# Kernel optimization log

Hardware: AMD Instinct MI355X
Metric: run time of the kernel (lower is better)

Reference implementation:

```python
"""Two layers of a causal hybrid decoder trunk with parallel head groups (Hymba-style).

Each layer:
  x -> x + W_out · concat[ A(h), B(h), C(h) ],  h = RMSNorm(x)
  x -> x + SwiGLU(RMSNorm(x))
where ONE combined input projection W_in produces every column consumed by the three mixers:
  A: chunked causal spatial-gating MLP (gMLP SGU, 128-position chunks, per-group 128x128 lower-triangular W_s)
  B: gated DeltaNet (short causal conv on q/k/v, L2-normed q/k, per-head decay, delta rule, chunked WY form)
  C: LongNet-style dilated sliding-window attention, branches (128,1),(512,4),(2048,16), keys gathered by stride,
     QK-norm, ALiBi, branch outputs combined by their softmax denominators.
Input  x: (BATCH, SEQ, D_MODEL) float32.  Output: (BATCH, SEQ, D_MODEL).
"""
import jax, jax.numpy as jnp
from jax import lax
import numpy as np

D_MODEL = 2048
BATCH = 8
SEQ = 2048
DEPTH = 2

HEAD_DIM = 128
A_GROUPS = 4
A_WIDTH = A_GROUPS * HEAD_DIM
A_CHUNK = 128
B_HEADS = 6
B_WIDTH = B_HEADS * HEAD_DIM
B_CONV = 4
B_CHUNK = 64
C_HEADS = 6
C_WIDTH = C_HEADS * HEAD_DIM
C_BRANCHES = ((128, 1), (512, 4), (2048, 16))
C_BLOCK = 128
MIX_WIDTH = A_WIDTH + B_WIDTH + C_WIDTH
FFN_HIDDEN = -(-8 * D_MODEL // (3 * 256)) * 256
IN_SIZES = (A_WIDTH, A_WIDTH,
            B_WIDTH, B_WIDTH, B_WIDTH, B_WIDTH, B_HEADS, B_HEADS,
            C_WIDTH, C_WIDTH, C_WIDTH)
IN_TOTAL = sum(IN_SIZES)
EPS = 1e-6


def rms_norm(x, g):
    xf = x.astype(jnp.float32)
    y = xf * lax.rsqrt(jnp.mean(xf * xf, axis=-1, keepdims=True) + EPS)
    return (y * g.astype(jnp.float32)).astype(x.dtype)


def l2_norm(x):
    return x * lax.rsqrt(jnp.sum(x * x, axis=-1, keepdims=True) + EPS)


def chunked_spatial_gating(u, v, sgu_g, w_s, b_s):
    bsz, s, _ = u.shape
    nc = s // A_CHUNK
    u = jax.nn.gelu(u)
    v = rms_norm(jax.nn.gelu(v).reshape(bsz, s, A_GROUPS, HEAD_DIM), sgu_g)
    v = v.reshape(bsz, nc, A_CHUNK, A_GROUPS, HEAD_DIM)
    causal = jnp.tril(jnp.ones((A_CHUNK, A_CHUNK), dtype=bool))
    w = jnp.where(causal[None], w_s, jnp.zeros_like(w_s)).astype(v.dtype)
    z = jnp.einsum('gij,bcjgd->bcigd', w, v) + b_s.T.astype(v.dtype)[None, None, :, :, None]
    return u * z.reshape(bsz, s, A_WIDTH)


def causal_depthwise_conv(x, w):
    k = w.shape[0]
    s = x.shape[1]
    xp = jnp.pad(x, ((0, 0), (k - 1, 0), (0, 0)))
    return sum(xp[:, j:j + s] * w[j].astype(x.dtype) for j in range(k))


def gated_delta_net(q, k, v, gate, beta_logit, a, conv_w, a_log, dt_bias, o_norm_g):
    bsz, s, _ = q.shape
    f32 = jnp.float32
    qkv = jax.nn.silu(causal_depthwise_conv(jnp.concatenate([q, k, v], axis=-1), conv_w))
    q, k, v = jnp.split(qkv, 3, axis=-1)
    to_heads = lambda t: t.reshape(bsz, s, B_HEADS, HEAD_DIM).transpose(0, 2, 1, 3).astype(f32)
    q = l2_norm(to_heads(q)) * (HEAD_DIM ** -0.5)
    k = l2_norm(to_heads(k))
    v = to_heads(v)
    beta = jax.nn.sigmoid(beta_logit.astype(f32)).transpose(0, 2, 1)
    g = (-jnp.exp(a_log.astype(f32))[None, None, :]
         * jax.nn.softplus(a.astype(f32) + dt_bias.astype(f32)[None, None, :])).transpose(0, 2, 1)
    nc = s // B_CHUNK
    chunk = lambda t: t.reshape(t.shape[:2] + (nc, B_CHUNK) + t.shape[3:])
    q, k, v, beta, g = map(chunk, (q, k, v, beta, g))
    g = jnp.cumsum(g, axis=-1)
    causal = jnp.tril(jnp.ones((B_CHUNK, B_CHUNK), dtype=bool))
    strict = jnp.tril(jnp.ones((B_CHUNK, B_CHUNK), dtype=bool), -1)
    gdiff = g[..., :, None] - g[..., None, :]
    decay_mat = jnp.exp(jnp.where(causal, gdiff, -jnp.inf))
    k_beta = k * beta[..., None]
    a_mat = jnp.einsum('bhnid,bhnjd->bhnij', k_beta, k) * jnp.where(strict, decay_mat, 0.0)
    m = a_mat + jnp.eye(B_CHUNK, dtype=f32)
    rhs = jnp.concatenate([v * beta[..., None], k_beta * jnp.exp(g)[..., None]], axis=-1)
    sol = lax.linalg.triangular_solve(m, rhs, left_side=True, lower=True, unit_diagonal=True)
    u_vals, w_keys = jnp.split(sol, 2, axis=-1)
    attn_intra = jnp.einsum('bhnid,bhnjd->bhnij', q, k) * decay_mat

    def step(state, xs):
        q_c, k_c, u_c, w_c, g_c, attn_c = xs
        v_new = u_c - jnp.einsum('bhik,bhkv->bhiv', w_c, state)
        o_c = (jnp.einsum('bhik,bhkv->bhiv', q_c * jnp.exp(g_c)[..., None], state)
               + jnp.einsum('bhij,bhjv->bhiv', attn_c, v_new))
        g_last = g_c[..., -1:]
        state = (state * jnp.exp(g_last)[..., None]
                 + jnp.einsum('bhik,bhiv->bhkv', k_c * jnp.exp(g_last - g_c)[..., None], v_new))
        return state, o_c

    xs = tuple(jnp.moveaxis(t, 2, 0) for t in (q, k, u_vals, w_keys, g, attn_intra))
    state0 = jnp.zeros((bsz, B_HEADS, HEAD_DIM, HEAD_DIM), f32)
    _, o = lax.scan(step, state0, xs)
    o = jnp.moveaxis(o, 0, 2).reshape(bsz, B_HEADS, s, HEAD_DIM).transpose(0, 2, 1, 3)
    gate = gate.reshape(bsz, s, B_HEADS, HEAD_DIM)
    y = rms_norm(o, o_norm_g) * jax.nn.silu(gate.astype(f32))
    return y.astype(gate.dtype).reshape(bsz, s, B_WIDTH)


def dilated_branch(q, k, v, slopes, window, dilation):
    bsz, s, h, hd = q.shape
    span = window // dilation
    seg = s // dilation
    nb = -(-seg // C_BLOCK)
    lp = nb * C_BLOCK

    def to_blocks(t):
        t = t.reshape(bsz, seg, dilation, h, hd)
        t = jnp.pad(t, ((0, 0), (0, lp - seg), (0, 0), (0, 0), (0, 0)))
        return t.reshape(bsz, nb, C_BLOCK, dilation, h, hd)

    qb, kb, vb = map(to_blocks, (q, k, v))
    prev = lambda t: jnp.pad(t, ((0, 0), (1, 0), (0, 0), (0, 0), (0, 0), (0, 0)))[:, :-1]
    kb = jnp.concatenate([prev(kb), kb], axis=2)
    vb = jnp.concatenate([prev(vb), vb], axis=2)
    scores = jnp.einsum('bnqrhd,bnkrhd->bnrhqk', qb, kb).astype(jnp.float32) * (hd ** -0.5)
    qi = jnp.arange(C_BLOCK)[:, None]
    kj = jnp.arange(2 * C_BLOCK)[None, :]
    delta = C_BLOCK + qi - kj
    in_band = (delta >= 0) & (delta <= span)
    key_exists = (jnp.arange(nb)[:, None, None] > 0) | (kj >= C_BLOCK)[None]
    mask = in_band[None] & key_exists
    bias = -slopes[:, None, None] * (delta * dilation).astype(jnp.float32)[None]
    sc = jnp.where(mask[None, :, None, None], scores + bias[None, None, None], -jnp.inf)
    mx = jnp.max(sc, axis=-1, keepdims=True)
    p = jnp.exp(sc - mx)
    den = jnp.sum(p, axis=-1, keepdims=True)
    out = jnp.einsum('bnrhqk,bnkrhd->bnqrhd', (p / den).astype(v.dtype), vb)
    lse = (mx + jnp.log(den))[..., 0]
    out = out.reshape(bsz, lp, dilation, h, hd)[:, :seg].reshape(bsz, s, h, hd)
    lse = lse.transpose(0, 1, 4, 2, 3).reshape(bsz, lp, dilation, h)[:, :seg].reshape(bsz, s, h)
    return out, lse


def dilated_attention(q, k, v, q_g, k_g, slopes):
    bsz, s, _ = q.shape
    to_heads = lambda t: t.reshape(bsz, s, C_HEADS, HEAD_DIM)
    q = rms_norm(to_heads(q), q_g)
    k = rms_norm(to_heads(k), k_g)
    v = to_heads(v)
    outs, lses = zip(*(dilated_branch(q, k, v, slopes, w, r) for (w, r) in C_BRANCHES))
    wts = jax.nn.softmax(jnp.stack(lses, axis=0), axis=0)
    out = jnp.sum(wts[..., None] * jnp.stack(outs, axis=0).astype(jnp.float32), axis=0)
    return out.astype(v.dtype).reshape(bsz, s, C_WIDTH)


def setup_inputs(seed: int = 0) -> dict:
    key = jax.random.key(seed)
    ks = jax.random.split(key, 16)
    f32 = jnp.float32
    nrm = lambda k, shape, scale: jax.random.normal(k, shape, f32) * scale
    gain = lambda k, shape: 1.0 + 0.02 * jax.random.normal(k, shape, f32)
    dt = jnp.exp(jax.random.uniform(ks[7], (DEPTH, B_HEADS), f32, np.log(1e-3), np.log(1e-1)))
    return {
        "x": jax.random.normal(ks[0], (BATCH, SEQ, D_MODEL), f32),
        "norm1_g": gain(ks[1], (DEPTH, D_MODEL)),
        "w_in": nrm(ks[2], (DEPTH, D_MODEL, IN_TOTAL), D_MODEL ** -0.5),
        "sgu_norm_g": gain(ks[3], (DEPTH, A_GROUPS, HEAD_DIM)),
        "w_spatial": nrm(ks[4], (DEPTH, A_GROUPS, A_CHUNK, A_CHUNK), A_CHUNK ** -0.5),
        "b_spatial": gain(ks[5], (DEPTH, A_GROUPS, A_CHUNK)),
        "conv_w": nrm(ks[6], (DEPTH, B_CONV, 3 * B_WIDTH), B_CONV ** -0.5),
        "a_log": jnp.log(jax.random.uniform(ks[8], (DEPTH, B_HEADS), f32, 1.0, 16.0)),
        "dt_bias": dt + jnp.log(-jnp.expm1(-dt)),
        "o_norm_g": gain(ks[9], (DEPTH, HEAD_DIM)),
        "q_norm_g": gain(ks[10], (DEPTH, HEAD_DIM)),
        "k_norm_g": gain(ks[11], (DEPTH, HEAD_DIM)),
        "w_out": nrm(ks[12], (DEPTH, MIX_WIDTH, D_MODEL), MIX_WIDTH ** -0.5),
        "norm2_g": gain(ks[13], (DEPTH, D_MODEL)),
        "w_gate_up": nrm(ks[14], (DEPTH, D_MODEL, 2 * FFN_HIDDEN), D_MODEL ** -0.5),
        "w_down": nrm(ks[15], (DEPTH, FFN_HIDDEN, D_MODEL), FFN_HIDDEN ** -0.5),
    }


def reference(x, norm1_g, w_in, sgu_norm_g, w_spatial, b_spatial, conv_w, a_log, dt_bias,
              o_norm_g, q_norm_g, k_norm_g, w_out, norm2_g, w_gate_up, w_down):
    slopes = jnp.exp2(-8.0 * (jnp.arange(C_HEADS, dtype=jnp.float32) + 1.0) / C_HEADS)
    offsets = np.cumsum(IN_SIZES)[:-1].tolist()
    for layer in range(DEPTH):
        h = rms_norm(x, norm1_g[layer])
        proj = jnp.einsum('bsd,de->bse', h, w_in[layer])
        (a_u, a_v, b_q, b_k, b_v, b_gate, b_beta, b_a, c_q, c_k, c_v) = jnp.split(proj, offsets, axis=-1)
        y_a = chunked_spatial_gating(a_u, a_v, sgu_norm_g[layer], w_spatial[layer], b_spatial[layer])
        y_b = gated_delta_net(b_q, b_k, b_v, b_gate, b_beta, b_a, conv_w[layer], a_log[layer],
                              dt_bias[layer], o_norm_g[layer])
        y_c = dilated_attention(c_q, c_k, c_v, q_norm_g[layer], k_norm_g[layer], slopes)
        mix = jnp.concatenate([y_a, y_b, y_c], axis=-1)
        x = x + jnp.einsum('bse,ed->bsd', mix, w_out[layer])
        h = rms_norm(x, norm2_g[layer])
        gt, up = jnp.split(jnp.einsum('bsd,df->bsf', h, w_gate_up[layer]), 2, axis=-1)
        x = x + jnp.einsum('bsf,fd->bsd', jax.nn.silu(gt) * up, w_down[layer])
    return x
```

## Files before the change

### kernel.hip

```cpp
#include <hip/hip_runtime.h>
#include <hip/hip_cooperative_groups.h>
#include <cstdio>
#include <cstdint>
namespace cg = cooperative_groups;
namespace pg8 {
#define PG8_LAS __attribute__((address_space(3)))
typedef unsigned short bf16_t;
typedef short bf16x8 __attribute__((ext_vector_type(8)));
typedef float f32x4 __attribute__((ext_vector_type(4)));
typedef unsigned u32x4 __attribute__((ext_vector_type(4)));
constexpr int BM = 256, BK = 64, HALF = 128, HTB = HALF * BK * 2  , STAGE_BYTES = 8 * HTB, NXCD = 8, WGM = 8;

__host__ __device__ __forceinline__ int lds_byte(int r, int c) { const int st = (r >> 4) * 2 + (c >> 5), rr = r & 15, cc = c & 31, ob = rr * 64 + cc * 2; return st * 1024 + (ob ^ (((ob >> 9) & 1) << 5)); }
__host__ __device__ __forceinline__ void stage_rc(int b, int& R, int& C) { const int st = b / 1024, sb = b % 1024, swz = sb ^ (((sb >> 9) & 1) << 5); R = (st >> 1) * 16 + swz / 64; C = (st & 1) * 32 + (swz % 64) / 2; }
__host__ __device__ __forceinline__ int perm32(int rho) { const int n = rho >> 4, i = rho & 15; return 8 * (i >> 2) + 4 * n + (i & 3); }

struct Unit { int pm, pn; };
struct Gemm { const bf16_t* A; const bf16_t* Bt; int M, N, K; };

struct StaticOrder {
    int nM, nN, nwg, G, c;
    __host__ __device__ void init(int M, int N, int G_, int c_) { nM = M / BM; nN = N / BM; nwg = nM * nN; G = G_; c = c_; }
    __host__ __device__ bool next(int i, Unit& u) const {
        const long L = (long)i * G + c; if (L >= nwg) return false;
// ... 338 lines not shown
__device__ __forceinline__ unsigned xb_add(unsigned* p, unsigned v) { return __hip_atomic_fetch_add(p, v, __ATOMIC_RELAXED, __HIP_MEMORY_SCOPE_AGENT); }
__device__ __forceinline__ unsigned xb_xcc_id() { return (unsigned)__builtin_amdgcn_s_getreg((3 << 11) | 20) & 0xFu; }
#define XB_SPIN(cond, bar) do { unsigned _sp = 0; while (cond) { __builtin_amdgcn_s_sleep(1); \
    if ((++_sp & 255u) == 0u) { if (xb_ld(&(bar)[XB_TMO])) break; if (_sp > XB_SPIN_CAP) { atomicAdd(&(bar)[XB_TMO], 1u); break; } } } } while (0)

struct XcdBarrier {
    unsigned* bar; unsigned x;
    volatile LAS unsigned* st;
};

__device__ __forceinline__ XcdBarrier xcd_barrier_post(unsigned* bar, volatile LAS unsigned* st) {
    XcdBarrier b; b.bar = bar; b.x = xb_xcc_id(); b.st = st;
    if (threadIdx.x == 0) (void)xb_add(&bar[XB_XCNT(b.x)], 1u);
    return b;
}
__device__ __forceinline__ void xcd_barrier_complete(unsigned* bar, unsigned x, unsigned& nloc, unsigned& nx) {
    const unsigned G = gridDim.x * gridDim.y * gridDim.z;
    unsigned sum, cnt, mine, sp = 0u;
    for (;;) {
        sum = 0u; cnt = 0u; mine = 0u;
#pragma unroll
        for (unsigned j = 0; j < 16; ++j) { const unsigned c = xb_ld(&bar[XB_XCNT(j)]); sum += c; cnt += (c > 0u) ? 1u : 0u; mine = (j == x) ? c : mine; }
        if (sum == G) break;
        __builtin_amdgcn_s_sleep(1);
        if ((++sp & 255u) == 0u) { if (xb_ld(&bar[XB_TMO])) break; if (sp > XB_SPIN_CAP) { atomicAdd(&bar[XB_TMO], 1u); break; } }
    }
    nloc = mine > 0u ? mine : 1u; nx = cnt > 0u ? cnt : 1u;
}

__device__ __forceinline__ void xcd_barrier(const XcdBarrier& b) {
    asm volatile("s_waitcnt vmcnt(0)" ::: "memory");
    __syncthreads();
    if (threadIdx.x == 0) {
        unsigned* bar = b.bar;
        __builtin_amdgcn_s_waitcnt(0);
        unsigned nloc = b.st[0], nx = b.st[1];
        if (nloc == 0u) { xcd_barrier_complete(bar, b.x, nloc, nx); b.st[0] = nloc; b.st[1] = nx; }
        const unsigned old = xb_add(&bar[XB_XSUB(b.x)], 1u);
        const unsigned gen = old / nloc;
        if (old + 1u == (gen + 1u) * nloc) {
            __builtin_amdgcn_fence(__ATOMIC_RELEASE, "agent");
            asm volatile("s_waitcnt vmcnt(0)" ::: "memory");
            const unsigned og = xb_add(&bar[XB_TOP], 1u);
            const unsigned tg = og / nx;
            if (og + 1u == (tg + 1u) * nx) xb_add(&bar[XB_TOPGEN], 1u);
            else XB_SPIN(xb_ld(&bar[XB_TOPGEN]) == tg, bar);
            __builtin_amdgcn_fence(__ATOMIC_ACQUIRE, "agent");
            xb_add(&bar[XB_XGEN(b.x)], 1u);
            asm volatile("s_waitcnt vmcnt(0)" ::: "memory");
        } else {
            XB_SPIN(xb_ld(&bar[XB_XGEN(b.x)]) == gen, bar);
            __builtin_amdgcn_fence(__ATOMIC_ACQUIRE, "agent");
            asm volatile("s_waitcnt vmcnt(0)" ::: "memory");
        }
    }
    __syncthreads();
}
DI void sgu_item(int item, const bf16* proj, const float* sgu_g, const float* w_s, const float* b_s, bf16* mix, LAS unsigned char* lds, int tid0) {
    const int tid = opaque(tid0);
    const int g = item & 3, c = (item >> 2) & 15, b = item >> 6;
    const size_t row0 = (size_t)b * SEQ + c * 128;
    LAS unsigned char* Vimg = lds; LAS unsigned char* Wimg = lds + 128 * 272;
    {
        const int i = tid >> 2, p = tid & 3;
        const bf16* src = proj + (row0 + i) * NPROJ + C_AV + g * 128 + p * 32;
        float y[32]; float ss = 0.f;
#pragma unroll
        for (int e = 0; e < 4; ++e) { const u32x4 raw = *(const u32x4*)(src + 8 * e); unpack8(raw, y + 8 * e); }
#pragma unroll
        for (int e = 0; e < 32; ++e) { y[e] = gelu_tanh(y[e]); ss += y[e] * y[e]; }
        ss += __shfl_xor(ss, 1); ss += __shfl_xor(ss, 2);
        const float rs = 1.0f / sqrtf(ss * (1.0f / 128.0f) + EPS);
        const float* gg = sgu_g + g * 128 + p * 32;
#pragma unroll
        for (int e = 0; e < 4; ++e) { float t[8];
#pragma unroll
            for (int k = 0; k < 8; ++k) t[k] = y[8 * e + k] * rs * gg[8 * e + k];
            *(LAS u32x4*)(Vimg + i * 272 + p * 64 + e * 16) = pack8(t); }
        const float* wsrc = w_s + ((size_t)g * 128 + i) * 128 + p * 32;
#pragma unroll
        for (int e = 0; e < 4; ++e) { const f32x4 a = *(const f32x4*)(wsrc + 8 * e), bb = *(const f32x4*)(wsrc + 8 * e + 4); float t[8];
#pragma unroll
            for (int k = 0; k < 4; ++k) { t[k] = (p * 32 + 8 * e + k <= i) ? a[k] : 0.f; t[4 + k] = (p * 32 + 8 * e + 4 + k <= i) ? bb[k] : 0.f; }
            *(LAS u32x4*)(Wimg + i * 272 + p * 64 + e * 16) = pack8(t); }
    }
    __syncthreads();
    const int w = tid >> 6, lane = tid & 63, r = lane & 15, q = lane >> 4;
    f32x4 acc[8];
#pragma unroll
    for (int dt = 0; dt < 8; ++dt) acc[dt] = (f32x4){0.f, 0.f, 0.f, 0.f};
    const int nks = (16 * (w + 1) + 31) >> 5;
    for (int ks = 0; ks < nks; ++ks) {
        const bf16x8 bfr = ld_frag(Wimg + (16 * w + r) * 272 + (32 * ks + 8 * q) * 2);
#pragma unroll
        for (int dt = 0; dt < 8; ++dt) { const LAS unsigned char* p0 = Vimg + (32 * ks + 8 * q + (r >> 2)) * 272 + (16 * dt + 4 * (r & 3)) * 2;
            acc[dt] = mfma16(tr_frag(p0, p0 + 4 * 272), bfr, acc[dt]); }
    }
    const int i = 16 * w + r; const float bsv = b_s[g * 128 + i];
    const bf16* up = proj + (row0 + i) * NPROJ + C_AU + g * 128 + 4 * q;
    bf16* op = mix + (row0 + i) * DM + g * 128 + 4 * q;
#pragma unroll
    for (int dt = 0; dt < 8; ++dt) { const u32x2 uu = *(const u32x2*)(up + 16 * dt);
        f32x4 o; o[0] = gelu_tanh(bflo(uu.x)) * (acc[dt][0] + bsv); o[1] = gelu_tanh(bfhi(uu.x)) * (acc[dt][1] + bsv); o[2] = gelu_tanh(bflo(uu.y)) * (acc[dt][2] + bsv); o[3] = gelu_tanh(bfhi(uu.y)) * (acc[dt][3] + bsv);
        *(u32x2*)(op + 16 * dt) = pack4(o); }
    __syncthreads();
}

DI void attn_item(int item, const bf16* proj, const float* qg, const float* kg, bf16* obr, float* lse, LAS unsigned char* lds, int tid0) {
    const int tid = opaque(tid0);
    const int sub = item % 48, bh = item / 48, h = bh % NH, b = bh / NH;
    int br, rr, n;
    if (sub < 16) { br = 0; rr = 0; n = sub; } else if (sub < 32) { br = 1; rr = (sub - 16) >> 2; n = (sub - 16) & 3; } else { br = 2; rr = sub - 32; n = 0; }
    const int dil = 1 << (2 * br);
    LAS unsigned char* Kimg = lds; LAS unsigned char* Vimg = lds + 256 * 272;
    const bf16* base = proj + (size_t)b * SEQ * NPROJ + h * 128;
    {
        const int piece = tid & 15;
        float kgv[8];
#pragma unroll
        for (int e = 0; e < 8; ++e) kgv[e] = kg[piece * 8 + e];
#pragma unroll 2
        for (int i = 0; i < 8; ++i) {
            const int row = (tid >> 4) + 32 * i, L = (n - 1) * 128 + row;
            u32x4 kv = {0u, 0u, 0u, 0u}, vv = {0u, 0u, 0u, 0u};
            if (L >= 0) { const bf16* p = base + (size_t)(L * dil + rr) * NPROJ + piece * 8; kv = *(const u32x4*)(p + C_CK); vv = *(const u32x4*)(p + C_CV); }
            float kf[8]; unpack8(kv, kf); float ss = 0.f;
#pragma unroll
            for (int e = 0; e < 8; ++e) ss += kf[e] * kf[e];
            ss += __shfl_xor(ss, 1); ss += __shfl_xor(ss, 2); ss += __shfl_xor(ss, 4); ss += __shfl_xor(ss, 8);
            const float rs = 1.0f / sqrtf(ss * (1.0f / 128.0f) + EPS);
#pragma unroll
            for (int e = 0; e < 8; ++e) kf[e] = kf[e] * rs * kgv[e];
            *(LAS u32x4*)(Kimg + row * 272 + piece * 16) = pack8(kf);
            *(LAS u32x4*)(Vimg + row * 272 + piece * 16) = vv;
        }
    }
    const int w = tid >> 6, lane = tid & 63, r = lane & 15, q = lane >> 4;
    const int qi = 16 * w + r, tokq = (n * 128 + qi) * dil + rr;
    bf16x8 qf[4];
    {
        const bf16* qp = base + (size_t)tokq * NPROJ + C_CQ + 8 * q;
        float qv[32]; float ss = 0.f;
#pragma unroll
        for (int s = 0; s < 4; ++s) { const u32x4 raw = *(const u32x4*)(qp + 32 * s); unpack8(raw, qv + 8 * s); }
#pragma unroll
        for (int e = 0; e < 32; ++e) ss += qv[e] * qv[e];
        ss += __shfl_xor(ss, 16); ss += __shfl_xor(ss, 32);
        const float rs = (1.0f / sqrtf(ss * (1.0f / 128.0f) + EPS)) * (0.08838834764831845f * LOG2E);
#pragma unroll
        for (int s = 0; s < 4; ++s) { float t[8];
#pragma unroll
            for (int e = 0; e < 8; ++e) t[e] = qv[8 * s + e] * rs * qg[32 * s + 8 * q + e];
            qf[s] = __builtin_bit_cast(bf16x8, pack8(t)); }
    }
    __syncthreads();
    const int kt0 = 2 * (w >> 1);
    f32x4 sc[10];
#pragma unroll
    for (int t = 0; t < 10; ++t) { f32x4 a4 = {0.f, 0.f, 0.f, 0.f};
#pragma unroll
        for (int s = 0; s < 4; ++s) a4 = mfma16(ld_frag(Kimg + (16 * (kt0 + t) + r) * 272 + (32 * s + 8 * q) * 2), qf[s], a4);
        sc[t] = a4; }
    const float sl2 = exp2f(-8.0f * (float)(h + 1) / 6.0f) * (float)dil * LOG2E;
    float mx = -INFINITY;
#pragma unroll
    for (int t = 0; t < 10; ++t)
#pragma unroll
        for (int jj = 0; jj < 4; ++jj) { const int kj = 16 * (kt0 + t) + 4 * q + jj, delta = 128 + qi - kj;
            const bool valid = (delta >= 0) && (delta <= 128) && (n > 0 || kj >= 128);
            const float v = valid ? sc[t][jj] - sl2 * (float)delta : -INFINITY; sc[t][jj] = v; mx = fmaxf(mx, v); }
    mx = fmaxf(mx, __shfl_xor(mx, 16)); mx = fmaxf(mx, __shfl_xor(mx, 32));
    float l = 0.f;
#pragma unroll
    for (int t = 0; t < 10; ++t)
#pragma unroll
        for (int jj = 0; jj < 4; ++jj) { const float p = __builtin_amdgcn_exp2f(sc[t][jj] - mx); sc[t][jj] = p; l += p; }
    l += __shfl_xor(l, 16); l += __shfl_xor(l, 32);
    bf16x8 pf[5];
#pragma unroll
    for (int pp = 0; pp < 5; ++pp) { u32x4 wv; wv.x = pk2(sc[2 * pp][0], sc[2 * pp][1]); wv.y = pk2(sc[2 * pp][2], sc[2 * pp][3]); wv.z = pk2(sc[2 * pp + 1][0], sc[2 * pp + 1][1]); wv.w = pk2(sc[2 * pp + 1][2], sc[2 * pp + 1][3]);
        pf[pp] = __builtin_bit_cast(bf16x8, wv); }
    f32x4 o[8];
#pragma unroll
    for (int dt = 0; dt < 8; ++dt) o[dt] = (f32x4){0.f, 0.f, 0.f, 0.f};
#pragma unroll
    for (int pp = 0; pp < 5; ++pp)
#pragma unroll
        for (int dt = 0; dt < 8; ++dt) { const LAS unsigned char* p0 = Vimg + (16 * (kt0 + 2 * pp) + 4 * q + (r >> 2)) * 272 + (16 * dt + 4 * (r & 3)) * 2;
            o[dt] = mfma16(tr_frag(p0, p0 + 16 * 272), pf[pp], o[dt]); }
    const float inv = 1.0f / l;
    const size_t orow = (size_t)br * M + (size_t)b * SEQ + tokq;
    bf16* op = obr + orow * 768 + h * 128 + 4 * q;
#pragma unroll
    for (int dt = 0; dt < 8; ++dt) *(u32x2*)(op + 16 * dt) = pack4(o[dt] * inv);
    if (q == 0) lse[orow * 6 + h] = (mx + __builtin_amdgcn_logf(l)) * LN2;
    __syncthreads();
}
DI void attn_combine(const bf16* obr, const float* lse, bf16* mix, int gi0, int nthreads) {
    const int gi = opaque(gi0);
    constexpr int UN = 4;
    for (int idx0 = gi; idx0 < M * 96; idx0 += nthreads * UN) {
        float l[UN][3]; u32x4 raw[UN][3]; int row[UN], c8[UN];
#pragma unroll
        for (int u = 0; u < UN; ++u) { int idx = idx0 + u * nthreads; if (idx >= M * 96) idx = M * 96 - 1; row[u] = idx / 96; c8[u] = idx % 96; const int h = c8[u] >> 4;
#pragma unroll
            for (int br = 0; br < 3; ++br) { l[u][br] = lse[((size_t)br * M + row[u]) * 6 + h]; raw[u][br] = *(const u32x4*)(obr + ((size_t)br * M + row[u]) * 768 + c8[u] * 8); } }
#pragma unroll
        for (int u = 0; u < UN; ++u) {
            const float mx = fmaxf(l[u][0], fmaxf(l[u][1], l[u][2]));
            float w0 = __expf(l[u][0] - mx), w1 = __expf(l[u][1] - mx), w2 = __expf(l[u][2] - mx); const float inv = 1.0f / (w0 + w1 + w2); w0 *= inv; w1 *= inv; w2 *= inv;
            float a[8], bq[8], cc[8]; unpack8(raw[u][0], a); unpack8(raw[u][1], bq); unpack8(raw[u][2], cc);
#pragma unroll
            for (int e = 0; e < 8; ++e) a[e] = w0 * a[e] + w1 * bq[e] + w2 * cc[e];
            if (idx0 + u * nthreads < M * 96) *(u32x4*)(mix + (size_t)row[u] * DM + 1280 + c8[u] * 8) = pack8(a);
        }
    }
}
DI void dn_conv16(const bf16* proj, int b, int tpos, int col, const float* cw, float* y) {
    float acc[16];
#pragma unroll
    for (int e = 0; e < 16; ++e) acc[e] = 0.f;
#pragma unroll
    for (int j = 0; j < 4; ++j) { const int tt = tpos - 3 + j;
        u32x4 x0 = {0u, 0u, 0u, 0u}, x1 = {0u, 0u, 0u, 0u};
        if (tt >= 0) { const bf16* p = proj + ((size_t)b * SEQ + tt) * NPROJ + col; x0 = *(const u32x4*)p; x1 = *(const u32x4*)(p + 8); }
        float xf[16]; unpack8(x0, xf); unpack8(x1, xf + 8);
        const f32x4* wp = (const f32x4*)(cw + (size_t)j * 2304);
#pragma unroll
        for (int e4 = 0; e4 < 4; ++e4) { const f32x4 wv = wp[e4];
#pragma unroll
            for (int k = 0; k < 4; ++k) acc[4 * e4 + k] += wv[k] * xf[4 * e4 + k]; } }
#pragma unroll
    for (int e = 0; e < 16; ++e) y[e] = silu_f(acc[e]);
}
DI void dn_prep_item(int item, const bf16* proj, const float* bd, const float* conv_w, const float* a_log, const float* dt_bias, unsigned char* dnall, float* gl_out, LAS unsigned char* lds, int tid0) {
    const int tid = opaque(tid0);
    const int n = item & 31, bh = item >> 5, h = bh % NH, b = bh / NH, t0 = 64 * n;
    unsigned char* dn = dnall + (size_t)item * DN_STRIDE;
    LAS unsigned char* Kimg = lds; LAS unsigned char* Qimg = lds + 17408; LAS unsigned char* KBG = lds + 34816; LAS unsigned char* VB = lds + 52224;
    LAS unsigned char* Amat = lds + 69632; LAS unsigned char* Timg = lds + 87040; LAS float* G = (LAS float*)(lds + 96256); LAS float* BETA = (LAS float*)(lds + 96512);
    const int w = tid >> 6, lane = tid & 63, r = lane & 15, q = lane >> 4;
    if (w == 0) {
        const size_t row = (size_t)b * SEQ + t0 + lane;
        const float bl = bd[row * 12 + h], av = bd[row * 12 + 6 + h];
        const float xx = av + dt_bias[h];
        const float sp = xx > 20.f ? xx : log1pf(expf(xx));
        float gs = -expf(a_log[h]) * sp;
#pragma unroll
        for (int o = 1; o < 64; o <<= 1) { const float t = __shfl_up(gs, o); if (lane >= o) gs += t; }
        G[lane] = gs; BETA[lane] = 1.0f / (1.0f + expf(-bl));
    }
    __syncthreads();
    {
        const int i = tid >> 3, p = tid & 7;
        const float gi = G[i], bi = BETA[i], eg = expf(gi);
        float y[16];
        dn_conv16(proj, b, t0 + i, C_BQ + h * 128 + 16 * p, conv_w + h * 128 + 16 * p, y);
        { float ss = 0.f;
#pragma unroll
            for (int e = 0; e < 16; ++e) ss += y[e] * y[e];
            ss += __shfl_xor(ss, 1); ss += __shfl_xor(ss, 2); ss += __shfl_xor(ss, 4);
            const float rs = (1.0f / sqrtf(ss + EPS)) * 0.08838834764831845f;
            float t[16], tg[16];
#pragma unroll
            for (int e = 0; e < 16; ++e) { t[e] = y[e] * rs; tg[e] = t[e] * eg; }
            *(LAS u32x4*)(Qimg + i * 272 + p * 32) = pack8(t); *(LAS u32x4*)(Qimg + i * 272 + p * 32 + 16) = pack8(t + 8);
            *(u32x4*)(dn + DN_QG + (i * 128 + 16 * p) * 2) = pack8(tg); *(u32x4*)(dn + DN_QG + (i * 128 + 16 * p + 8) * 2) = pack8(tg + 8); }
        dn_conv16(proj, b, t0 + i, C_BK + h * 128 + 16 * p, conv_w + 768 + h * 128 + 16 * p, y);
        { float ss = 0.f;
#pragma unroll
            for (int e = 0; e < 16; ++e) ss += y[e] * y[e];
            ss += __shfl_xor(ss, 1); ss += __shfl_xor(ss, 2); ss += __shfl_xor(ss, 4);
            const float rs = 1.0f / sqrtf(ss + EPS);
            float t[16], tg[16];
#pragma unroll
            for (int e = 0; e < 16; ++e) { t[e] = y[e] * rs; tg[e] = t[e] * (bi * eg); }
            *(LAS u32x4*)(Kimg + i * 272 + p * 32) = pack8(t); *(LAS u32x4*)(Kimg + i * 272 + p * 32 + 16) = pack8(t + 8);
            *(LAS u32x4*)(KBG + i * 272 + p * 32) = pack8(tg); *(LAS u32x4*)(KBG + i * 272 + p * 32 + 16) = pack8(tg + 8); }
        dn_conv16(proj, b, t0 + i, C_BV + h * 128 + 16 * p, conv_w + 1536 + h * 128 + 16 * p, y);
        { float t[16];
#pragma unroll
            for (int e = 0; e < 16; ++e) t[e] = y[e] * bi;
            *(LAS u32x4*)(VB + i * 272 + p * 32) = pack8(t); *(LAS u32x4*)(VB + i * 272 + p * 32 + 16) = pack8(t + 8); }
    }
    __syncthreads();
    {
        const int it = w & 3;
        const int i = 16 * it + r; const float gi = G[i], bi = BETA[i];
#pragma unroll
        for (int e = 0; e < 2; ++e) { const int jt = 2 * (w >> 2) + e;
            f32x4 kk = {0.f, 0.f, 0.f, 0.f}, qk = {0.f, 0.f, 0.f, 0.f};
#pragma unroll
            for (int s = 0; s < 4; ++s) { const bf16x8 a = ld_frag(Kimg + (16 * jt + r) * 272 + (32 * s + 8 * q) * 2);
                kk = mfma16(a, ld_frag(Kimg + (16 * it + r) * 272 + (32 * s + 8 * q) * 2), kk);
                qk = mfma16(a, ld_frag(Qimg + (16 * it + r) * 272 + (32 * s + 8 * q) * 2), qk); }
            f32x4 av, at;
#pragma unroll
            for (int jj = 0; jj < 4; ++jj) { const int j = 16 * jt + 4 * q + jj; const float dec = (j <= i) ? expf(gi - G[j]) : 0.f;
                av[jj] = (j < i) ? bi * kk[jj] * dec : 0.f; at[jj] = qk[jj] * dec; }
            *(LAS f32x4*)(Amat + i * 272 + (16 * jt + 4 * q) * 4) = av;
            *(u32x2*)(dn + DN_ATT + (i * 64 + 16 * jt + 4 * q) * 2) = pack4(at); }
    }
    __syncthreads();
#ifndef NO_TINV
    if (w == 0) {
        LAS float* Tl = (LAS float*)(lds + 96768);
#pragma unroll 1
        for (int i = 0; i < 64; ++i) {
            const LAS float* arow = (const LAS float*)(Amat + i * 272);
            float s0 = arow[lane], s1 = 0.f, s2 = 0.f, s3 = 0.f;
            int j = 0;
            for (; j + 3 < i; j += 4) { const f32x4 a4 = *(const LAS f32x4*)(arow + j);
                s0 += a4[0] * Tl[(j + 0) * 64 + lane]; s1 += a4[1] * Tl[(j + 1) * 64 + lane]; s2 += a4[2] * Tl[(j + 2) * 64 + lane]; s3 += a4[3] * Tl[(j + 3) * 64 + lane]; }
            for (; j < i; ++j) s0 += arow[j] * Tl[j * 64 + lane];
            const float t = -((s0 + s1) + (s2 + s3));
            Tl[i * 64 + lane] = t;
            *(LAS unsigned short*)(Timg + i * 144 + lane * 2) = (unsigned short)(pk2(t, 0.f) & 0xffffu);
        }
        asm volatile("s_waitcnt lgkmcnt(0)" ::: "memory");
        *(LAS unsigned short*)(Timg + lane * 144 + lane * 2) = (unsigned short)0x3F80u;
    }
#endif
    __syncthreads();
    {
        const int ct = w & 3; const float glast = G[63];
        bf16x8 tf[2];
#pragma unroll
        for (int ks = 0; ks < 2; ++ks) tf[ks] = ld_frag(Timg + (16 * ct + r) * 144 + (32 * ks + 8 * q) * 2);
        float dk4[4];
#pragma unroll
        for (int jj = 0; jj < 4; ++jj) dk4[jj] = expf(glast - G[16 * ct + 4 * q + jj]);
#pragma unroll
        for (int e = 0; e < 4; ++e) { const int dt = 4 * (w >> 2) + e;
            f32x4 au = {0.f, 0.f, 0.f, 0.f}, aw = {0.f, 0.f, 0.f, 0.f};
#pragma unroll
            for (int ks = 0; ks < 2; ++ks) { const int ro = (32 * ks + 8 * q + (r >> 2)) * 272 + (16 * dt + 4 * (r & 3)) * 2;
                au = mfma16(tf[ks], tr_frag(VB + ro, VB + ro + 4 * 272), au);
                aw = mfma16(tr_frag(KBG + ro, KBG + ro + 4 * 272), tf[ks], aw); }
            *(u32x2*)(dn + DN_UT + ((16 * dt + r) * 64 + 16 * ct + 4 * q) * 2) = pack4(au);
            *(u32x2*)(dn + DN_WK + ((16 * ct + r) * 128 + 16 * dt + 4 * q) * 2) = pack4(aw);
            const s16x4 kv = tr4(Kimg + (16 * ct + 4 * q + (r >> 2)) * 272 + (16 * dt + 4 * (r & 3)) * 2);
            f32x4 kd;
#pragma unroll
            for (int jj = 0; jj < 4; ++jj) kd[jj] = __uint_as_float(((unsigned)(unsigned short)kv[jj]) << 16) * dk4[jj];
            *(u32x2*)(dn + DN_KDT + ((16 * dt + r) * 64 + 16 * ct + 4 * q) * 2) = pack4(kd); }
        if (tid == 0) gl_out[item] = expf(glast);
    }
    __syncthreads();
}
struct ScanOps { bf16x8 wf[4], qf[4], af[2]; u32x2 uu[2]; float g; };
DI void scan_load(ScanOps& o, const unsigned char* dn, const float* gl, int ci, int ct, int dvs, int dvt0, int nt0, int r, int q) {
#pragma unroll
    for (int ks = 0; ks < 4; ++ks) { o.wf[ks] = *(const bf16x8*)(dn + DN_WK + ((16 * ct + r) * 128 + 32 * ks + 8 * q) * 2); o.qf[ks] = *(const bf16x8*)(dn + DN_QG + ((16 * ct + r) * 128 + 32 * ks + 8 * q) * 2); }
#pragma unroll
    for (int e = 0; e < 2; ++e) o.uu[e] = *(const u32x2*)(dn + DN_UT + ((dvs * 64 + 16 * (dvt0 + e) + r) * 64 + 16 * ct + 4 * q) * 2);
#pragma unroll
    for (int ks = 0; ks < 2; ++ks) o.af[ks] = *(const bf16x8*)(dn + DN_ATT + ((16 * ct + r) * 64 + 32 * ks + 8 * q) * 2);
    o.g = gl[ci];
}
DI void scan_step(const ScanOps& c, const unsigned char* dn, f32x4 (&Sacc)[4], float* op, LAS unsigned char* Simg, LAS unsigned char* VNT, int ct, int dvt0, int mt, int nt0, int r, int q) {
    f32x4 wsa[2], qsa[2];
    bf16x8 kf[4][2];
#pragma unroll
    for (int e = 0; e < 4; ++e)
#pragma unroll
        for (int ks = 0; ks < 2; ++ks) kf[e][ks] = *(const bf16x8*)(dn + DN_KDT + ((16 * (nt0 + e) + r) * 64 + 32 * ks + 8 * q) * 2);
#pragma unroll
    for (int e = 0; e < 2; ++e) { wsa[e] = (f32x4){0.f, 0.f, 0.f, 0.f}; qsa[e] = (f32x4){0.f, 0.f, 0.f, 0.f}; }
#pragma unroll
    for (int ks = 0; ks < 4; ++ks)
#pragma unroll
        for (int e = 0; e < 2; ++e) { const LAS unsigned char* p0 = Simg + (32 * ks + 8 * q + (r >> 2)) * 144 + (16 * (dvt0 + e) + 4 * (r & 3)) * 2;
            const bf16x8 sf = tr_frag(p0, p0 + 4 * 144);
            wsa[e] = mfma16(c.wf[ks], sf, wsa[e]); qsa[e] = mfma16(c.qf[ks], sf, qsa[e]); }
#pragma unroll
    for (int e = 0; e < 2; ++e) { const int dv = 16 * (dvt0 + e) + r; const u32x2 uu = c.uu[e];
        f32x4 vn; vn[0] = bflo(uu.x) - wsa[e][0]; vn[1] = bfhi(uu.x) - wsa[e][1]; vn[2] = bflo(uu.y) - wsa[e][2]; vn[3] = bfhi(uu.y) - wsa[e][3];
        *(LAS u32x2*)(VNT + dv * 144 + (16 * ct + 4 * q) * 2) = pack4(vn); }
    lds_barrier();
#pragma unroll
    for (int ks = 0; ks < 2; ++ks)
#pragma unroll
        for (int e = 0; e < 2; ++e) qsa[e] = mfma16(c.af[ks], ld_frag(VNT + (16 * (dvt0 + e) + r) * 144 + (32 * ks + 8 * q) * 2), qsa[e]);
#pragma unroll
    for (int e = 0; e < 2; ++e)
#pragma unroll
        for (int jj = 0; jj < 4; ++jj) op[(size_t)jj * 768 + 16 * (dvt0 + e)] = qsa[e][jj];
    bf16x8 af2[2];
#pragma unroll
    for (int ks = 0; ks < 2; ++ks) af2[ks] = ld_frag(VNT + (16 * mt + r) * 144 + (32 * ks + 8 * q) * 2);
#pragma unroll
    for (int e = 0; e < 4; ++e) { Sacc[e] = Sacc[e] * c.g;
#pragma unroll
        for (int ks = 0; ks < 2; ++ks) Sacc[e] = mfma16(af2[ks], kf[e][ks], Sacc[e]);
        *(LAS u32x2*)(Simg + (16 * (nt0 + e) + r) * 144 + (16 * mt + 4 * q) * 2) = pack4(Sacc[e]); }
    lds_barrier();
}
DI void dn_scan_item(int item, const unsigned char* dnall, const float* gl, float* odn, LAS unsigned char* lds, int tid0) {
    const int tid = opaque(tid0);
    const int dvs = item & 1, bh = item >> 1, h = bh % NH, b = bh / NH;
    LAS unsigned char* Simg = lds; LAS unsigned char* VNT = lds + 18432;
    for (int u = tid; u < 18432 / 16; u += NTHR) *(LAS u32x4*)(Simg + u * 16) = (u32x4){0u, 0u, 0u, 0u};
    const int w = tid >> 6, lane = tid & 63, r = lane & 15, q = lane >> 4;
    const int ct = w >> 1, dvt0 = 2 * (w & 1), mt = w & 3, nt0 = 4 * (w >> 2);
    f32x4 Sacc[4];
#pragma unroll
    for (int e = 0; e < 4; ++e) Sacc[e] = (f32x4){0.f, 0.f, 0.f, 0.f};
    const unsigned char* dn0 = dnall + (size_t)(bh * 32) * DN_STRIDE;
    float* op0 = odn + ((size_t)b * SEQ + 16 * ct + 4 * q) * 768 + h * 128 + dvs * 64 + r;
    ScanOps A, B;
    scan_load(A, dn0, gl, bh * 32, ct, dvs, dvt0, nt0, r, q);
    __syncthreads();
#pragma unroll 1
    for (int n = 0; n < 32; n += 2) {
        scan_load(B, dn0 + (size_t)(n + 1) * DN_STRIDE, gl, bh * 32 + n + 1, ct, dvs, dvt0, nt0, r, q);
        scan_step(A, dn0 + (size_t)n * DN_STRIDE, Sacc, op0 + (size_t)(64 * n) * 768, Simg, VNT, ct, dvt0, mt, nt0, r, q);
        const int n2 = (n + 2 < 32) ? n + 2 : 31;
        scan_load(A, dn0 + (size_t)n2 * DN_STRIDE, gl, bh * 32 + n2, ct, dvs, dvt0, nt0, r, q);
        scan_step(B, dn0 + (size_t)(n + 1) * DN_STRIDE, Sacc, op0 + (size_t)(64 * (n + 1)) * 768, Simg, VNT, ct, dvt0, mt, nt0, r, q);
    }
}
DI void dn_gate_phase(const float* odn, const bf16* proj, const float* ong, bf16* mix, int gw, int ngw, int lane0) {
    const int lane = opaque(lane0);
    const int sub = lane >> 4, l16 = lane & 15;
    float gv[8];
#pragma unroll
    for (int e = 0; e < 8; ++e) gv[e] = ong[l16 * 8 + e];
    constexpr int UN = 4, NIT = M * NH / 4;
    for (int it0 = gw; it0 < NIT; it0 += ngw * UN) {
        f32x4 o0[UN], o1[UN]; u32x4 graw[UN]; int row[UN], hh[UN];
#pragma unroll
        for (int u = 0; u < UN; ++u) { int it = it0 + u * ngw; if (it >= NIT) it = NIT - 1; const int idx = it * 4 + sub; row[u] = idx / NH; hh[u] = idx % NH;
            const float* op = odn + (size_t)row[u] * 768 + hh[u] * 128 + l16 * 8; o0[u] = *(const f32x4*)op; o1[u] = *(const f32x4*)(op + 4);
            graw[u] = *(const u32x4*)(proj + (size_t)row[u] * NPROJ + C_BG + hh[u] * 128 + l16 * 8); }
#pragma unroll
        for (int u = 0; u < UN; ++u) {
            float ss = (o0[u][0] * o0[u][0] + o0[u][1] * o0[u][1]) + (o0[u][2] * o0[u][2] + o0[u][3] * o0[u][3]) + (o1[u][0] * o1[u][0] + o1[u][1] * o1[u][1]) + (o1[u][2] * o1[u][2] + o1[u][3] * o1[u][3]);
            ss += __shfl_xor(ss, 1); ss += __shfl_xor(ss, 2); ss += __shfl_xor(ss, 4); ss += __shfl_xor(ss, 8);
            const float rs = 1.0f / sqrtf(ss * (1.0f / 128.0f) + EPS);
            float gt[8]; unpack8(graw[u], gt);
            float y[8];
#pragma unroll
            for (int e = 0; e < 4; ++e) { y[e] = o0[u][e] * rs * gv[e] * silu_f(gt[e]); y[4 + e] = o1[u][e] * rs * gv[4 + e] * silu_f(gt[4 + e]); }
            if (it0 + u * ngw < NIT) *(u32x4*)(mix + (size_t)row[u] * DM + 512 + hh[u] * 128 + l16 * 8) = pack8(y);
        }
    }
}

struct Args { const float* in[16]; float* out; unsigned char* ws; };
#ifndef MK_SKIP_MIX
#define MK_SKIP_MIX 0
#endif
#ifndef REP_M1
#define REP_M1 1
#endif
#ifndef REP_M2
#define REP_M2 1
#endif
#ifndef REP_G13
#define REP_G13 1
#endif
__global__ void __launch_bounds__(NTHR, 2) hybrid_fwd(Args a) {
    extern __shared__ __attribute__((aligned(16))) unsigned char lds_raw[];
    LAS unsigned char* lds = (LAS unsigned char*)lds_raw;
    cg::grid_group grid = cg::this_grid();
    volatile LAS unsigned* bst = (volatile LAS unsigned*)(lds + LDS_BYTES - 64);
    if (threadIdx.x < 2) bst[threadIdx.x] = 0u;
    __syncthreads();
    const XcdBarrier xbar = xcd_barrier_post((unsigned*)(a.ws + WS_CTL), bst);
    const int tid = threadIdx.x, lane = tid & 63, wave = __builtin_amdgcn_readfirstlane(tid >> 6);
    const int G = gridDim.x, bx = blockIdx.x, gw = bx * 8 + wave, ngw = G * 8;
    unsigned char* ws = a.ws;
    bf16* Hb = (bf16*)(ws + WS_H); bf16* PROJ = (bf16*)(ws + WS_PROJ); float* BD = (float*)(ws + WS_BD); unsigned char* DN = ws + WS_DN; float* GL = (float*)(ws + WS_GL);
    float* ODN = (float*)(ws + WS_ODN); bf16* OBR = (bf16*)(ws + WS_OBR); float* LSE = (float*)(ws + WS_LSE);
    bf16* MIX = Hb; bf16* ACT = PROJ;

#ifdef EXTRA_SYNCS
    for (int es = 0; es < EXTRA_SYNCS; ++es) xcd_barrier(xbar);
#endif
    weight_prep(a.in, ws, lds, gw, ngw, wave, lane);
    __syncthreads();
    norm_phase(a.in[I_X], a.in[I_N1G], Hb, a.in[I_WIN], BD, lds, gw, ngw, tid, lane);
    grid.sync();
#pragma unroll 1
    for (int s = 1; s < DEPTH * 9; ++s) {
        const int l = s / 9, ph = s - 9 * l;
        const unsigned char* wl = ws + WS_W + (size_t)l * SZ_WL;
        if (ph == 0) {
            norm_phase(a.out, a.in[I_N1G] + (size_t)l * DM, Hb, a.in[I_WIN] + (size_t)l * DM * IN_TOTAL, BD, lds, gw, ngw, tid, lane);
        } else if (ph == 1) {
            pg8::Gemm g{Hb, (const bf16*)wl, M, NPROJ, DM}; pg8::StaticOrder S; S.init(M, NPROJ, G, bx);
            pg8::EpiBf16<0> E{PROJ, NPROJ, nullptr, 0, 0, 1.f};
            pg8::gemm_phase<pg8::EpiBf16<0>, pg8::StaticOrder, true, true>(lds, g, S, E);
        } else if (ph == 2) {
            for (int it = bx; it < 2304 + 1536 + 512; it += G) {
                if (it < 2304) attn_item(it, PROJ, a.in[I_QNG] + l * HD, a.in[I_KNG] + l * HD, OBR, LSE, lds, tid);
                else if (it < 2304 + 1536) dn_prep_item(it - 2304, PROJ, BD, a.in[I_CONVW] + (size_t)l * 4 * 2304, a.in[I_ALOG] + l * NH, a.in[I_DTB] + l * NH, DN, GL, lds, tid);
                else sgu_item(it - 3840, PROJ, a.in[I_SGUG] + l * 512, a.in[I_WS] + (size_t)l * 4 * 128 * 128, a.in[I_BS] + l * 512, MIX, lds, tid);
            }
        } else if (ph == 3) {
            if (G > NSCAN) {
                if (bx < NSCAN) dn_scan_item(bx, DN, GL, ODN, lds, tid);
                else attn_combine(OBR, LSE, MIX, (bx - NSCAN) * NTHR + tid, (G - NSCAN) * NTHR);
            } else {
                for (int it = bx; it < NSCAN; it += G) { dn_scan_item(it, DN, GL, ODN, lds, tid); __syncthreads(); }
                attn_combine(OBR, LSE, MIX, bx * NTHR + tid, G * NTHR);
            }
        } else if (ph == 4) {
            dn_gate_phase(ODN, PROJ, a.in[I_ONG] + l * HD, MIX, gw, ngw, lane);
        } else if (ph == 5) {
            pg8::Gemm g{MIX, (const bf16*)(wl + SZ_WIN), M, DM, DM}; pg8::StaticOrder S; S.init(M, DM, G, bx);
            pg8::EpiResF32 E{(l == 0) ? a.in[I_X] : a.out, a.out, DM};
            pg8::gemm_phase<pg8::EpiResF32, pg8::StaticOrder, true, true>(lds, g, S, E);
        } else if (ph == 6) {
            norm_phase(a.out, a.in[I_N2G] + (size_t)l * DM, Hb, nullptr, nullptr, lds, gw, ngw, tid, lane);
        } else if (ph == 7) {
            pg8::Gemm g{Hb, (const bf16*)(wl + SZ_WIN + SZ_WOUT), M, 2 * FF, DM}; pg8::StaticOrder S; S.init(M, 2 * FF, G, bx);
            pg8::EpiSwiGLU E{ACT, FF};
            pg8::gemm_phase<pg8::EpiSwiGLU, pg8::StaticOrder, true, true>(lds, g, S, E);
        } else {
            pg8::Gemm g{ACT, (const bf16*)(wl + SZ_WIN + SZ_WOUT + SZ_WGU), M, DM, FF}; pg8::StaticOrder S; S.init(M, DM, G, bx);
            pg8::EpiResF32 E{a.out, a.out, DM};
            pg8::gemm_phase<pg8::EpiResF32, pg8::StaticOrder, true, true>(lds, g, S, E);
        }
        if (s + 1 < DEPTH * 9) xcd_barrier(xbar);
    }
}

extern "C" void kernel_launch(void* const* d_in, const int* in_sizes, int n_in, void* d_out, int out_size, void* d_ws, size_t ws_size, hipStream_t stream) {
    static int grid = 0;
    if (grid == 0) {
        if (n_in != 16 || in_sizes[0] != M * DM || out_size != M * DM || ws_size < WS_END) { fprintf(stderr, "kernel_launch: unexpected shapes / workspace (n_in %d, ws %zu, need %zu); nothing launched\n", n_in, ws_size, (size_t)WS_END); grid = -1; return; }
        int dev = 0, cus = 0, per_cu = 0;
        if (hipGetDevice(&dev) != hipSuccess || hipDeviceGetAttribute(&cus, hipDeviceAttributeMultiprocessorCount, dev) != hipSuccess) { grid = -1; return; }
        if (hipFuncSetAttribute((const void*)hybrid_fwd, hipFuncAttributeMaxDynamicSharedMemorySize, LDS_BYTES) != hipSuccess) { fprintf(stderr, "kernel_launch: hipFuncSetAttribute failed\n"); grid = -1; return; }
        if (hipOccupancyMaxActiveBlocksPerMultiprocessor(&per_cu, (const void*)hybrid_fwd, NTHR, LDS_BYTES) != hipSuccess || per_cu < 1) { fprintf(stderr, "kernel_launch: occupancy query says %d blocks per CU\n", per_cu); per_cu = 1; }
        (void)hipGetLastError();
        grid = cus;
    }
    if (grid < 0) return;
    if (hipMemsetAsync((char*)d_ws + WS_CTL, 0, CTL_BYTES, stream) != hipSuccess) { fprintf(stderr, "kernel_launch: memset of the barrier words failed\n"); return; }
    Args a{};
    for (int i = 0; i < 16; ++i) a.in[i] = (const float*)d_in[i];
    a.out = (float*)d_out; a.ws = (unsigned char*)d_ws;
    void* args[] = {&a};
    hipError_t e = hipLaunchCooperativeKernel((const void*)hybrid_fwd, dim3(grid), dim3(NTHR), args, LDS_BYTES, stream);
    if (e != hipSuccess) fprintf(stderr, "kernel_launch: cooperative launch failed: %s (grid %d)\n", hipGetErrorString(e), grid);
}
```

Baseline: 4.590 ms.

## Block the DeltaNet triangular inverse into two diagonal solves plus MFMA off-diagonal block

Replaces the single-wave 64-step serial forward substitution for the WY T-matrix with a block-split: two 32x32 diagonal blocks are inverted in parallel by the two half-waves of one wave, with the running row held in registers. The off-diagonal block is then formed as -T22·A21·T11 using two MFMA passes spread across four waves, while other waves zero and pack operands in parallel. This shortens the serial latency chain in dn_prep_item, at the cost of extra barriers and a bf16 rounding of the intermediate products. It also adds compile-time probe knobs (REP_MASK, M1_REP_TYPE) that repeat phases or items but are disabled by default.

Measured after the change: 4.205 ms. -8.4%, faster.

```diff
diff --git a/kernel.hip b/kernel.hip
--- a/kernel.hip
+++ b/kernel.hip
@@ -664,25 +664,54 @@
             *(u32x2*)(dn + DN_ATT + (i * 64 + 16 * jt + 4 * q) * 2) = pack4(at); }
     }
     __syncthreads();
-#ifndef NO_TINV
+    LAS unsigned char* A21img = lds + 96768; LAS unsigned char* Ximg = lds + 99328;
     if (w == 0) {
-        LAS float* Tl = (LAS float*)(lds + 96768);
-#pragma unroll 1
-        for (int i = 0; i < 64; ++i) {
-            const LAS float* arow = (const LAS float*)(Amat + i * 272);
-            float s0 = arow[lane], s1 = 0.f, s2 = 0.f, s3 = 0.f;
-            int j = 0;
-            for (; j + 3 < i; j += 4) { const f32x4 a4 = *(const LAS f32x4*)(arow + j);
-                s0 += a4[0] * Tl[(j + 0) * 64 + lane]; s1 += a4[1] * Tl[(j + 1) * 64 + lane]; s2 += a4[2] * Tl[(j + 2) * 64 + lane]; s3 += a4[3] * Tl[(j + 3) * 64 + lane]; }
-            for (; j < i; ++j) s0 += arow[j] * Tl[j * 64 + lane];
-            const float t = -((s0 + s1) + (s2 + s3));
-            Tl[i * 64 + lane] = t;
-            *(LAS unsigned short*)(Timg + i * 144 + lane * 2) = (unsigned short)(pk2(t, 0.f) & 0xffffu);
+        const int hb = lane >> 5, c = lane & 31;
+        unsigned abv = (unsigned)(size_t)(Amat + hb * (32 * 272 + 32 * 4));
+        float N[32];
+#pragma unroll
+        for (int i = 0; i < 32; ++i) {
+            const LAS unsigned char* ab = (const LAS unsigned char*)(size_t)abv;
+            float s0 = *(const LAS float*)(ab + i * 272 + c * 4), s1 = 0.f, s2 = 0.f, s3 = 0.f;
+#pragma unroll
+            for (int j4 = 0; j4 < (i + 3) / 4; ++j4) { const f32x4 a4 = *(const LAS f32x4*)(ab + i * 272 + j4 * 16);
+                if (4 * j4 + 0 < i) s0 += a4[0] * N[4 * j4 + 0];
+                if (4 * j4 + 1 < i) s1 += a4[1] * N[4 * j4 + 1];
+                if (4 * j4 + 2 < i) s2 += a4[2] * N[4 * j4 + 2];
+                if (4 * j4 + 3 < i) s3 += a4[3] * N[4 * j4 + 3]; }
+            N[i] = -((s0 + s1) + (s2 + s3));
+            if (i & 1) asm volatile("" : "+v"(abv) : "v"(N[i]));
         }
+        LAS unsigned char* tb = Timg + (32 * hb) * 144 + (32 * hb + c) * 2;
+#pragma unroll
+        for (int i = 0; i < 32; i += 2) { const unsigned pr = pk2(N[i], N[i + 1]);
+            *(LAS unsigned short*)(tb + i * 144) = (unsigned short)(pr & 0xffffu);
+            *(LAS unsigned short*)(tb + (i + 1) * 144) = (unsigned short)(pr >> 16); }
         asm volatile("s_waitcnt lgkmcnt(0)" ::: "memory");
-        *(LAS unsigned short*)(Timg + lane * 144 + lane * 2) = (unsigned short)0x3F80u;
-    }
-#endif
+        *(LAS unsigned short*)(tb + c * 144) = (unsigned short)0x3F80u;
+    } else if (w == 1) {
+        const int i = lane >> 1, hf = lane & 1;
+        *(LAS u32x4*)(Timg + i * 144 + 64 + hf * 32) = (u32x4){0u, 0u, 0u, 0u}; *(LAS u32x4*)(Timg + i * 144 + 64 + hf * 32 + 16) = (u32x4){0u, 0u, 0u, 0u};
+    } else if (w < 4) {
+        const int t = (w - 2) * 64 + lane, i = t >> 2, j0 = (t & 3) * 8;
+        const f32x4 a = *(const LAS f32x4*)(Amat + (32 + i) * 272 + j0 * 4), bb = *(const LAS f32x4*)(Amat + (32 + i) * 272 + j0 * 4 + 16);
+        u32x4 o; o.x = pk2(a[0], a[1]); o.y = pk2(a[2], a[3]); o.z = pk2(bb[0], bb[1]); o.w = pk2(bb[2], bb[3]);
+        *(LAS u32x4*)(A21img + i * 80 + j0 * 2) = o;
+    }
+    __syncthreads();
+    if (w < 4) {
+        const int it = w >> 1, ctile = w & 1;
+        const LAS unsigned char* p0 = Timg + (8 * q + (r >> 2)) * 144 + (16 * ctile + 4 * (r & 3)) * 2;
+        const f32x4 x = mfma16(tr_frag(p0, p0 + 4 * 144), ld_frag(A21img + (16 * it + r) * 80 + 16 * q), (f32x4){0.f, 0.f, 0.f, 0.f});
+        *(LAS u32x2*)(Ximg + (16 * it + r) * 80 + (16 * ctile + 4 * q) * 2) = pack4(x);
+    }
+    __syncthreads();
+    if (w < 4) {
+        const int it = w >> 1, ctile = w & 1;
+        const LAS unsigned char* p0 = Ximg + (8 * q + (r >> 2)) * 80 + (16 * ctile + 4 * (r & 3)) * 2;
+        const f32x4 y = mfma16(tr_frag(p0, p0 + 4 * 80), ld_frag(Timg + (32 + 16 * it + r) * 144 + (32 + 8 * q) * 2), (f32x4){0.f, 0.f, 0.f, 0.f});
+        *(LAS u32x2*)(Timg + (32 + 16 * it + r) * 144 + (16 * ctile + 4 * q) * 2) = pack4(-y);
+    }
     __syncthreads();
     {
         const int ct = w & 3; const float glast = G[63];
@@ -844,6 +873,10 @@
     __syncthreads();
     norm_phase(a.in[I_X], a.in[I_N1G], Hb, a.in[I_WIN], BD, lds, gw, ngw, tid, lane);
     grid.sync();
+#ifndef REP_MASK
+#define REP_MASK 0
+#endif
+    bool rep_done = false;
 #pragma unroll 1
     for (int s = 1; s < DEPTH * 9; ++s) {
         const int l = s / 9, ph = s - 9 * l;
@@ -855,7 +888,11 @@
             pg8::EpiBf16<0> E{PROJ, NPROJ, nullptr, 0, 0, 1.f};
             pg8::gemm_phase<pg8::EpiBf16<0>, pg8::StaticOrder, true, true>(lds, g, S, E);
         } else if (ph == 2) {
-            for (int it = bx; it < 2304 + 1536 + 512; it += G) {
+#ifndef M1_REP_TYPE
+#define M1_REP_TYPE -1
+#endif
+            for (int it = bx; it < 2304 + 1536 + 512; it += G)
+            for (int rr = 0; rr < (((it < 2304) ? 0 : (it < 3840) ? 1 : 2) == M1_REP_TYPE ? 2 : 1); ++rr) {
                 if (it < 2304) attn_item(it, PROJ, a.in[I_QNG] + l * HD, a.in[I_KNG] + l * HD, OBR, LSE, lds, tid);
                 else if (it < 2304 + 1536) dn_prep_item(it - 2304, PROJ, BD, a.in[I_CONVW] + (size_t)l * 4 * 2304, a.in[I_ALOG] + l * NH, a.in[I_DTB] + l * NH, DN, GL, lds, tid);
                 else sgu_item(it - 3840, PROJ, a.in[I_SGUG] + l * 512, a.in[I_WS] + (size_t)l * 4 * 128 * 128, a.in[I_BS] + l * 512, MIX, lds, tid);
@@ -886,6 +923,7 @@
             pg8::gemm_phase<pg8::EpiResF32, pg8::StaticOrder, true, true>(lds, g, S, E);
         }
         if (s + 1 < DEPTH * 9) xcd_barrier(xbar);
+        if (REP_MASK) { if (((REP_MASK >> ph) & 1) && !rep_done) { --s; rep_done = true; } else rep_done = false; }
     }
 }
 
```
